# Optimization experiments

Hardware: AMD Instinct MI355X
Metric: run time of the kernel (lower is better)

The kernel has to match this reference:

```python
import math
import jax, jax.numpy as jnp
from jax import lax

D_MODEL = 1024
BATCH = 8
SEQ = 8192
DEPTH = 4
DEC_BATCH = 8
DEC_SEQ = 64
PAST_LEN = 1024

CHUNK = 64
N_META = 16
N_HEADS = 8
HEAD_DIM = 64
HD2 = 2 * HEAD_DIM
ATTN_WIDTH = N_HEADS * HD2
N_BUCKETS = 32
MAX_DISTANCE = 128
POOL_WINDOWS = (2, 4, 8, 16)
N_POOL_GROUPS = len(POOL_WINDOWS)
POOL_GROUP = D_MODEL // N_POOL_GROUPS
POOL_STATE = max(POOL_WINDOWS) - 1
D_FF = 4 * D_MODEL
N_ATTN_LAYERS = (DEPTH + 1) // 2
N_POOL_LAYERS = DEPTH // 2
Q_BLOCK = 128
EPS = 1e-6
SUBLN_EPS = 1e-5
NEG_INF = -1e30


def rms_norm(x, g, eps=EPS):
    xf = x.astype(jnp.float32)
    y = xf * lax.rsqrt(jnp.mean(xf * xf, axis=-1, keepdims=True) + eps)
    return (y * g.astype(jnp.float32)).astype(x.dtype)


def t5_bucket(rel):
    nb = N_BUCKETS // 2
    max_exact = nb // 2
    ret = jnp.where(rel > 0, nb, 0)
    n = jnp.abs(rel)
    nf = jnp.maximum(n, 1).astype(jnp.float32)
    large = max_exact + (jnp.log(nf / max_exact) / math.log(MAX_DISTANCE / max_exact)
                         * (nb - max_exact)).astype(jnp.int32)
    large = jnp.minimum(large, nb - 1)
    return ret + jnp.where(n < max_exact, n, large)


def rel_bias(q_pos, k_pos, table):
    bucket = t5_bucket(k_pos[None, :] - q_pos[:, None])
    return jnp.transpose(table[bucket].astype(jnp.float32), (2, 0, 1))


def diff_lambda(lq1, lk1, lq2, lk2, lam_init):
    f32 = lambda a: a.astype(jnp.float32)
    return (jnp.exp(jnp.sum(f32(lq1) * f32(lk1))) - jnp.exp(jnp.sum(f32(lq2) * f32(lk2)))
            + lam_init)


def qkv_proj(h, w_qkv):
    B, L, _ = h.shape
    qkv = jnp.einsum('bld,de->ble', h, w_qkv).reshape(B, L, 3, N_HEADS, HD2)
    return qkv[:, :, 0], qkv[:, :, 1], qkv[:, :, 2]


def diff_attend(q, k, v, bias, mask, lam, subln_g, lam_init):
    scale = HEAD_DIM ** -0.5
    s1 = jnp.einsum('bqhd,bkhd->bhqk', q[..., :HEAD_DIM], k[..., :HEAD_DIM]).astype(jnp.float32) * scale + bias
    s2 = jnp.einsum('bqhd,bkhd->bhqk', q[..., HEAD_DIM:], k[..., HEAD_DIM:]).astype(jnp.float32) * scale + bias
    s1 = jnp.where(mask, s1, NEG_INF)
    s2 = jnp.where(mask, s2, NEG_INF)
    p = jax.nn.softmax(s1, axis=-1) - lam * jax.nn.softmax(s2, axis=-1)
    o = jnp.einsum('bhqk,bkhd->bqhd', p.astype(v.dtype), v)
    o = rms_norm(o, subln_g, SUBLN_EPS) * (1.0 - lam_init)
    B, Lq = q.shape[:2]
    return o.reshape(B, Lq, ATTN_WIDTH)


def attend_rows(q, k_new, v_new, prev_k, prev_v, prev_pos, pos0, lam, subln_g, lam_init, rel_table):
    B, L = q.shape[:2]
    P = prev_k.shape[1]
    k_all = jnp.concatenate([jnp.broadcast_to(prev_k, (B,) + prev_k.shape[1:]), k_new], axis=1)
    v_all = jnp.concatenate([jnp.broadcast_to(prev_v, (B,) + prev_v.shape[1:]), v_new], axis=1)
    k_pos = jnp.concatenate([prev_pos.astype(jnp.int32), pos0 + jnp.arange(L, dtype=jnp.int32)])
    k_chunk = jnp.concatenate([jnp.full((P,), -1, jnp.int32), jnp.arange(L, dtype=jnp.int32) // CHUNK])

    def block(q_blk, start):
        idx = start + jnp.arange(q_blk.shape[1], dtype=jnp.int32)
        mask = k_chunk[None, :] <= (idx // CHUNK)[:, None]
        bias = rel_bias(pos0 + idx, k_pos, rel_table)
        return diff_attend(q_blk, k_all, v_all, bias, mask, lam, subln_g, lam_init)

    if L > Q_BLOCK:
        nblk = L // Q_BLOCK
        qb = q.reshape(B, nblk, Q_BLOCK, N_HEADS, HD2).swapaxes(0, 1)
        o = lax.map(lambda a: block(a[0], a[1] * Q_BLOCK), (qb, jnp.arange(nblk, dtype=jnp.int32)))
        return o.swapaxes(0, 1).reshape(B, L, ATTN_WIDTH)
    return block(q, 0)


def pool_mix(ext, n_prev, w_pool, scale):
    B, T, _ = ext.shape
    h = ext[:, n_prev:]
    L = T - n_prev
    c = jnp.cumsum(ext.astype(jnp.float32), axis=1)
    cnt = jnp.arange(1, T + 1, dtype=jnp.float32)[None, :, None]
    means = []
    for g, w in enumerate(POOL_WINDOWS):
        cg = c[..., g * POOL_GROUP:(g + 1) * POOL_GROUP]
        lower = jnp.pad(cg, ((0, 0), (w, 0), (0, 0)))[:, :T]
        means.append((cg - lower) / jnp.minimum(cnt, w))
    pooled = jnp.concatenate(means, axis=-1)[:, n_prev:]
    d = (pooled - h.astype(jnp.float32)).astype(ext.dtype).reshape(B, L, N_POOL_GROUPS, POOL_GROUP)
    y = jnp.einsum('blgc,gce->blge', d, w_pool).reshape(B, L, D_MODEL)
    return y * scale


def sq_relu_mlp(h, w_up, w_down):
    u = jnp.einsum('bld,df->blf', h, w_up)
    return jnp.einsum('blf,fd->bld', jnp.square(jax.nn.relu(u)), w_down)


def trunk(x, prev_k, prev_v, prev_pos, pos0, pool_prev, state_only_last,
          rel_table, norm_mix_pre, norm_mix_post, norm_ffn_pre, norm_ffn_post,
          w_qkv, lambda_q1, lambda_k1, lambda_q2, lambda_k2, subln_g, w_o,
          w_pool, pool_scale, w_up, w_down):
    ks, vs, tails = [], [], []
    for i in range(DEPTH):
        h = rms_norm(x, norm_mix_pre[i])
        last_state_only = state_only_last and i == DEPTH - 1
        if i % 2 == 0:
            a = i // 2
            q, k, v = qkv_proj(h, w_qkv[a])
            ks.append(k)
            vs.append(v)
            if last_state_only:
                break
            lam_init = 0.8 - 0.6 * math.exp(-0.3 * i)
            lam = diff_lambda(lambda_q1[a], lambda_k1[a], lambda_q2[a], lambda_k2[a], lam_init)
            o = attend_rows(q, k, v, prev_k[a], prev_v[a], prev_pos, pos0, lam, subln_g[a], lam_init, rel_table)
            y = jnp.einsum('ble,ed->bld', o, w_o[a])
        else:
            p = i // 2
            prev = pool_prev[p]
            ext = jnp.concatenate([jnp.broadcast_to(prev, (h.shape[0],) + prev.shape[1:]), h], axis=1)
            tails.append(ext[:, -POOL_STATE:])
            if last_state_only:
                break
            y = pool_mix(ext, prev.shape[1], w_pool[p], pool_scale[p])
        x = x + rms_norm(y, norm_mix_post[i])
        x = x + rms_norm(sq_relu_mlp(rms_norm(x, norm_ffn_pre[i]), w_up[i], w_down[i]), norm_ffn_post[i])
    return x, ks, vs, tails


def setup_inputs(seed: int = 0) -> dict:
    key = jax.random.key(seed)
    ks = jax.random.split(key, 24)
    n = lambda k, s, sc: jax.random.normal(k, s, jnp.float32) * sc
    return {
        "x_prompt": n(ks[0], (BATCH, SEQ, D_MODEL), 1.0),
        "x_sample": n(ks[1], (DEC_BATCH, DEC_SEQ, D_MODEL), 1.0),
        "cache_k": n(ks[2], (N_ATTN_LAYERS, DEC_BATCH, PAST_LEN, N_HEADS, HD2), 1.0),
        "cache_v": n(ks[3], (N_ATTN_LAYERS, DEC_BATCH, PAST_LEN, N_HEADS, HD2), 1.0),
        "state_pool": n(ks[4], (N_POOL_LAYERS, DEC_BATCH, POOL_STATE, D_MODEL), 1.0),
        "meta_tokens": n(ks[5], (N_META, D_MODEL), 1.0),
        "rel_bias_table": n(ks[6], (N_BUCKETS, N_HEADS), 0.5),
        "norm_mix_pre": 1.0 + n(ks[7], (DEPTH, D_MODEL), 0.05),
        "norm_mix_post": 1.0 + n(ks[8], (DEPTH, D_MODEL), 0.05),
        "norm_ffn_pre": 1.0 + n(ks[9], (DEPTH, D_MODEL), 0.05),
        "norm_ffn_post": 1.0 + n(ks[10], (DEPTH, D_MODEL), 0.05),
        "w_qkv": n(ks[11], (N_ATTN_LAYERS, D_MODEL, 3 * ATTN_WIDTH), D_MODEL ** -0.5),
        "lambda_q1": n(ks[12], (N_ATTN_LAYERS, HEAD_DIM), 0.1),
        "lambda_k1": n(ks[13], (N_ATTN_LAYERS, HEAD_DIM), 0.1),
        "lambda_q2": n(ks[14], (N_ATTN_LAYERS, HEAD_DIM), 0.1),
        "lambda_k2": n(ks[15], (N_ATTN_LAYERS, HEAD_DIM), 0.1),
        "subln_g": 1.0 + n(ks[16], (N_ATTN_LAYERS, HD2), 0.05),
        "w_o": n(ks[17], (N_ATTN_LAYERS, ATTN_WIDTH, D_MODEL), ATTN_WIDTH ** -0.5),
        "w_pool": n(ks[18], (N_POOL_LAYERS, N_POOL_GROUPS, POOL_GROUP, POOL_GROUP), POOL_GROUP ** -0.5),
        "pool_scale": 1.0 + n(ks[19], (N_POOL_LAYERS, D_MODEL), 0.1),
        "w_up": n(ks[20], (DEPTH, D_MODEL, D_FF), D_MODEL ** -0.5),
        "w_down": n(ks[21], (DEPTH, D_FF, D_MODEL), D_FF ** -0.5),
    }


def reference(x_prompt, x_sample, cache_k, cache_v, state_pool, meta_tokens, rel_bias_table,
              norm_mix_pre, norm_mix_post, norm_ffn_pre, norm_ffn_post, w_qkv,
              lambda_q1, lambda_k1, lambda_q2, lambda_k2, subln_g, w_o, w_pool, pool_scale,
              w_up, w_down):
    weights = (rel_bias_table, norm_mix_pre, norm_mix_post, norm_ffn_pre, norm_ffn_post,
               w_qkv, lambda_q1, lambda_k1, lambda_q2, lambda_k2, subln_g, w_o,
               w_pool, pool_scale, w_up, w_down)
    mdt = meta_tokens.dtype

    empty_kv = [jnp.zeros((1, 0, N_HEADS, HD2), mdt) for _ in range(N_ATTN_LAYERS)]
    empty_pool = [jnp.zeros((1, 0, D_MODEL), mdt) for _ in range(N_POOL_LAYERS)]
    _, meta_k, meta_v, meta_tail = trunk(meta_tokens[None], empty_kv, empty_kv,
                                         jnp.zeros((0,), jnp.int32), 0, empty_pool, True, *weights)

    y_prompt, k_p, v_p, tail_p = trunk(x_prompt, meta_k, meta_v, jnp.arange(N_META, dtype=jnp.int32),
                                       N_META, meta_tail, False, *weights)

    past = cache_k.shape[2]
    bd = x_sample.shape[0]
    prev_k_s = [jnp.concatenate([jnp.broadcast_to(meta_k[a], (bd,) + meta_k[a].shape[1:]), cache_k[a]], axis=1)
                for a in range(N_ATTN_LAYERS)]
    prev_v_s = [jnp.concatenate([jnp.broadcast_to(meta_v[a], (bd,) + meta_v[a].shape[1:]), cache_v[a]], axis=1)
                for a in range(N_ATTN_LAYERS)]
    prev_pos_s = jnp.concatenate([jnp.arange(N_META, dtype=jnp.int32) - N_META,
                                  jnp.arange(past, dtype=jnp.int32)])
    y_sample, k_s, v_s, tail_s = trunk(x_sample, prev_k_s, prev_v_s, prev_pos_s, past,
                                       [state_pool[p] for p in range(N_POOL_LAYERS)], False, *weights)

    bp = x_prompt.shape[0]
    k_prompt = jnp.stack([jnp.concatenate([jnp.broadcast_to(meta_k[a], (bp,) + meta_k[a].shape[1:]), k_p[a]], axis=1)
                          for a in range(N_ATTN_LAYERS)])
    v_prompt = jnp.stack([jnp.concatenate([jnp.broadcast_to(meta_v[a], (bp,) + meta_v[a].shape[1:]), v_p[a]], axis=1)
                          for a in range(N_ATTN_LAYERS)])
    pool_prompt = jnp.stack(tail_p)
    k_sample = jnp.stack(k_s)
    v_sample = jnp.stack(v_s)
    pool_sample = jnp.stack(tail_s)
    return (y_prompt, y_sample, k_prompt, v_prompt, pool_prompt, k_sample, v_sample, pool_sample)
```

## Files before the change

### kernel.hip

```cpp
#include <hip/hip_runtime.h>
#include <hip/hip_cooperative_groups.h>
#include <hip/hip_bf16.h>
#include <cstdio>
#include <cstdint>
namespace cg = cooperative_groups;
namespace pg8 {
#define PG8_LAS __attribute__((address_space(3)))
typedef unsigned short bf16_t;
typedef short bf16x8 __attribute__((ext_vector_type(8)));
typedef float f32x4 __attribute__((ext_vector_type(4)));
typedef unsigned u32x4 __attribute__((ext_vector_type(4)));
constexpr int BM = 256, BK = 64, HALF = 128, HTB = HALF * BK * 2  , STAGE_BYTES = 8 * HTB, NXCD = 8, WGM = 8;

__host__ __device__ __forceinline__ int lds_byte(int r, int c) { const int st = (r >> 4) * 2 + (c >> 5), rr = r & 15, cc = c & 31, ob = rr * 64 + cc * 2; return st * 1024 + (ob ^ (((ob >> 9) & 1) << 5)); }
__host__ __device__ __forceinline__ void stage_rc(int b, int& R, int& C) { const int st = b / 1024, sb = b % 1024, swz = sb ^ (((sb >> 9) & 1) << 5); R = (st >> 1) * 16 + swz / 64; C = (st & 1) * 32 + (swz % 64) / 2; }
__host__ __device__ __forceinline__ int perm32(int rho) { const int n = rho >> 4, i = rho & 15; return 8 * (i >> 2) + 4 * n + (i & 3); }

struct Unit { int pm, pn; };
struct Gemm { const bf16_t* A; const bf16_t* Bt; int M, N, K, lda, ldb, acs; };

struct StaticOrder {
    int nM, nN, nwg, G, c;
    __host__ __device__ void init(int M, int N, int G_, int c_) { nM = M / BM; nN = N / BM; nwg = nM * nN; G = G_; c = c_; }
    __host__ __device__ bool next(int i, Unit& u) const {
        const long L = (long)i * G + c; if (L >= nwg) return false;
        int wgid = (int)L; { const int q = nwg / NXCD, r = nwg % NXCD, xcd = wgid % NXCD, off = wgid / NXCD; wgid = (xcd < r ? xcd * (q + 1) : r * (q + 1) + (xcd - r) * q) + off; }
        const int nig = WGM * nN, gid = wgid / nig, fm = gid * WGM, gsz = (nM - fm) < WGM ? (nM - fm) : WGM;
        u.pm = fm + ((wgid % nig) % gsz); u.pn = (wgid % nig) / gsz; return true;
    }
    __device__ __forceinline__ void a_ready(const Unit&) const {}
    __device__ __forceinline__ void done(const Unit&) const {}
};

__device__ __forceinline__ unsigned cvt_pk_bf16(float lo, float hi) { unsigned r; asm volatile("v_cvt_pk_bf16_f32 %0, %1, %2" : "=v"(r) : "v"(lo), "v"(hi)); return r; }
template <int ACT  > struct EpiBf16 {
    static constexpr bool PERM = true, AFTER_DRAIN = false;
    bf16_t* O; int ldc;
    __device__ __forceinline__ void operator()(const f32x4 (&acc)[2][2][4][2], const Unit& u, int wr, int wc, int fr, int fq) const {
        asm volatile("" : "+v"(fr), "+v"(fq));
        const int row0 = u.pm * BM + wr * 64 + fr; const int col0 = u.pn * BM + wc * 32 + 8 * fq;
#pragma unroll
        for (int ai = 0; ai < 2; ++ai)
#pragma unroll
            for (int m = 0; m < 4; ++m) { bf16_t* rowp = O + (size_t)(row0 + ai * HALF + m * 16) * ldc + col0;
#pragma unroll
                for (int bj = 0; bj < 2; ++bj) { f32x4 v0 = acc[ai][bj][m][0], v1 = acc[ai][bj][m][1];
                    if (ACT == 2) {
#pragma unroll
                        for (int e = 0; e < 4; ++e) { float a = fmaxf(v0[e], 0.f), b = fmaxf(v1[e], 0.f); v0[e] = a * a; v1[e] = b * b; } }
                    u32x4 w; w.x = cvt_pk_bf16(v0[0], v0[1]); w.y = cvt_pk_bf16(v0[2], v0[3]); w.z = cvt_pk_bf16(v1[0], v1[1]); w.w = cvt_pk_bf16(v1[2], v1[3]);
                    *(u32x4*)(rowp + bj * HALF) = w; } }
    }
};
struct EpiQKV {
    static constexpr bool PERM = true, AFTER_DRAIN = false;
    unsigned char* ws; float* out; int a;
    __device__ __forceinline__ void operator()(const f32x4 (&acc)[2][2][4][2], const Unit& u, int wr, int wc, int fr, int fq) const {
        const size_t MiB_ = 1u << 20;
        asm volatile("" : "+v"(fr), "+v"(fq));
        const int t3 = u.pn >> 2; const int colb = (u.pn & 3) * 256 + wc * 32 + 8 * fq;
        bf16_t* X; float* Fp = nullptr; int rbase, jump = 0, s0 = 0; float sc = 1.f;
        if (t3 == 0) { X = (bf16_t*)(ws + 213 * MiB_); rbase = u.pm * BM; sc = 0.125f * 1.4426950408889634f; }
        else if (u.pm < 256) { const int b = u.pm >> 5; rbase = b * 8208 + 16 + (u.pm & 31) * 256; X = (bf16_t*)(ws + (t3 == 1 ? 473 : 602) * MiB_);
            Fp = out + (t3 == 1 ? (size_t)67633152 : (size_t)202113024) + (size_t)a * 8 * 8208 * 1024 + (size_t)rbase * 1024; }
        else if (u.pm < 258) { s0 = (u.pm - 256) * 256; rbase = 1040 + s0; jump = 1040; X = (bf16_t*)(ws + (t3 == 1 ? 731 : 767) * MiB_) + (size_t)a * (9 * MiB_);
            Fp = out + (t3 == 1 ? (size_t)336838656 : (size_t)337887232) + (size_t)a * 512 * 1024 + (size_t)s0 * 1024; }
// ... 2 lines not shown
        for (int ai = 0; ai < 2; ++ai)
#pragma unroll
            for (int m = 0; m < 4; ++m) { const int rit = ai * HALF + wr * 64 + m * 16 + fr;
                bf16_t* xr = X + (unsigned)((rbase + rit + ((s0 + rit) >> 6) * jump) * 1024 + colb); float* fr_ = Fp + (unsigned)(rit * 1024 + colb);
#pragma unroll
                for (int bj = 0; bj < 2; ++bj) { const f32x4 v0 = acc[ai][bj][m][0], v1 = acc[ai][bj][m][1]; const f32x4 s0v = v0 * sc, s1v = v1 * sc;
                    u32x4 w; w.x = cvt_pk_bf16(s0v[0], s0v[1]); w.y = cvt_pk_bf16(s0v[2], s0v[3]); w.z = cvt_pk_bf16(s1v[0], s1v[1]); w.w = cvt_pk_bf16(s1v[2], s1v[3]);
                    *(u32x4*)(xr + bj * HALF) = w;
                    if (t3 != 0) { *(f32x4*)(fr_ + bj * HALF) = v0; *(f32x4*)(fr_ + bj * HALF + 4) = v1; } } }
    }
};
template <class Epi, class Sched, bool ALIGN_EPI = false, bool SP2 = false>
__device__ __forceinline__ void gemm_phase(PG8_LAS unsigned char* lds, const Gemm g, const Sched& S, const Epi& E, const int tid_in) {
    int tid_ = tid_in; asm volatile("" : "+v"(tid_));
    const int tid = tid_, wid = __builtin_amdgcn_readfirstlane(tid >> 6), lane = tid & 63, wr = wid >> 2, wc = wid & 3, fr = lane & 15, fq = lane >> 4;
    const int K = g.K, nt = K / BK;
    unsigned voffA[2], voffB[2];
#pragma unroll
    for (int i = 0; i < 2; ++i) { int R, C; stage_rc(tid * 16 + i * 8192, R, C); const int Rb = Epi::PERM ? ((R & ~31) + perm32(R & 31)) : R;
        voffA[i] = (unsigned)(R * g.lda + C) * 2u; voffB[i] = (unsigned)(Rb * g.ldb + C) * 2u; }
    const size_t kstep = (size_t)(BK * 2);
    const size_t hstepA = (size_t)HALF * g.lda * 2, hstepB = (size_t)HALF * g.ldb * 2;
    const size_t tstepA = 2 * hstepA, tstepB = 2 * hstepB;
    const unsigned ldsw = (unsigned)wid * 1024u;
    const int aoff = lds_byte(wr * 64 + fr, fq * 8), boff = lds_byte(wc * 32 + fr, fq * 8);
#define PG8_SA(b, h) (((b) * 2 + (h)) * HTB)
#define PG8_SB(b, h) ((4 + (b) * 2 + (h)) * HTB)
#define PG8_STAGE(bufoff, gbase, voff) do { _Pragma("unroll") for (int _i = 0; _i < 2; ++_i) \
        __builtin_amdgcn_global_load_lds((const unsigned*)((const char*)(gbase) + (voff)[_i]), (PG8_LAS unsigned*)(lds + (bufoff) + ldsw + _i * 8192), 16, 0, 0); } while (0)
#define PG8_LDA(dst, b, h) do { _Pragma("unroll") for (int m = 0; m < 4; ++m) _Pragma("unroll") for (int k = 0; k < 2; ++k) dst[m][k] = *(const PG8_LAS bf16x8*)(lds + PG8_SA(b, h) + aoff + m * 2048 + k * 1024); } while (0)
#define PG8_LDB(dst, b, h) do { _Pragma("unroll") for (int n = 0; n < 2; ++n) _Pragma("unroll") for (int k = 0; k < 2; ++k) dst[n][k] = *(const PG8_LAS bf16x8*)(lds + PG8_SB(b, h) + boff + n * 2048 + k * 1024); } while (0)
// ... 3 lines not shown
#define PG8_WAIT_L(n) asm volatile("s_waitcnt lgkmcnt(" #n ")" ::: "memory")
#define PG8_BAR __builtin_amdgcn_s_barrier()
#define PG8_SCHED __builtin_amdgcn_sched_barrier(0)
    Unit cur, nxt; int ui = 0;
    if (!S.next(0, cur)) return;
    f32x4 acc[2][2][4][2];
#pragma unroll
    for (int a = 0; a < 2; ++a)
#pragma unroll
        for (int b = 0; b < 2; ++b)
#pragma unroll
            for (int m = 0; m < 4; ++m)
#pragma unroll
                for (int n = 0; n < 2; ++n) acc[a][b][m][n] = (f32x4){0.f, 0.f, 0.f, 0.f};
    bf16x8 At[4][2], B0[2][2], B1[2][2];
    const char* cA = (const char*)g.A + (size_t)cur.pm * tstepA + (size_t)cur.pn * g.acs; const char* cB = (const char*)g.Bt + (size_t)cur.pn * tstepB;
    S.a_ready(cur);
    if constexpr (SP2) {
        PG8_STAGE(PG8_SB(0, 0), cB, voffB); PG8_STAGE(PG8_SB(0, 1), cB + hstepB, voffB); PG8_STAGE(PG8_SA(0, 0), cA, voffA); PG8_STAGE(PG8_SA(0, 1), cA + hstepA, voffA);
        if (wr == 1) PG8_BAR;
        PG8_WAIT_V(2); PG8_BAR;
        PG8_STAGE(PG8_SB(1, 0), cB + kstep, voffB); PG8_STAGE(PG8_SA(1, 0), cA + kstep, voffA); PG8_STAGE(PG8_SB(1, 1), cB + hstepB + kstep, voffB);
        PG8_WAIT_V(6); PG8_BAR;
    } else {
        PG8_STAGE(PG8_SB(0, 0), cB, voffB); PG8_STAGE(PG8_SA(0, 0), cA, voffA); PG8_STAGE(PG8_SB(0, 1), cB + hstepB, voffB); PG8_STAGE(PG8_SA(0, 1), cA + hstepA, voffA);
        if (wr == 1) PG8_BAR;
        PG8_WAIT_V(4); PG8_BAR;
        PG8_STAGE(PG8_SB(1, 0), cB + kstep, voffB); PG8_STAGE(PG8_SA(1, 0), cA + kstep, voffA); PG8_STAGE(PG8_SB(1, 1), cB + hstepB + kstep, voffB);
        PG8_WAIT_V(6); PG8_BAR;
    }
    for (;;) {
        const bool has_next = S.next(ui + 1, nxt);
        const char* nA = has_next ? (const char*)g.A + (size_t)nxt.pm * tstepA + (size_t)nxt.pn * g.acs : cA; const char* nB = has_next ? (const char*)g.Bt + (size_t)nxt.pn * tstepB : cB;
        for (int t = 0; t < nt; t += 2) {
            const bool last = (t == nt - 2);
            const char* a1 = cA + (size_t)(t + 1) * kstep;
            const char* a2 = last ? nA : cA + (size_t)(t + 2) * kstep; const char* b2 = last ? nB : cB + (size_t)(t + 2) * kstep;
            const char* a3 = a2 + kstep; const char* b3 = b2 + kstep;
            if (last && has_next) S.a_ready(nxt);
            if constexpr (SP2) {
            PG8_LDB(B0, 0, 0); PG8_LDB(B1, 0, 1); PG8_SCHED; PG8_LDA(At, 0, 0); PG8_STAGE(PG8_SA(1, 1), a1 + hstepA, voffA);
            PG8_WAIT_V(8); PG8_WAIT_L(0); PG8_BAR; PG8_MMA(0, 0, At, B0); PG8_MMA(0, 1, At, B1); PG8_BAR; PG8_SCHED;
            PG8_LDA(At, 0, 1); PG8_STAGE(PG8_SB(0, 0), b2, voffB); PG8_STAGE(PG8_SB(0, 1), b2 + hstepB, voffB); PG8_STAGE(PG8_SA(0, 0), a2, voffA);
            PG8_WAIT_V(8); PG8_WAIT_L(0); PG8_BAR; PG8_MMA(1, 0, At, B0); PG8_MMA(1, 1, At, B1); PG8_BAR; PG8_SCHED;
            PG8_LDB(B0, 1, 0); PG8_LDB(B1, 1, 1); PG8_SCHED; PG8_LDA(At, 1, 0); PG8_STAGE(PG8_SA(0, 1), a2 + hstepA, voffA);
            PG8_WAIT_V(8); PG8_WAIT_L(0); PG8_BAR; PG8_MMA(0, 0, At, B0); PG8_MMA(0, 1, At, B1); PG8_BAR; PG8_SCHED;
            PG8_LDA(At, 1, 1); PG8_STAGE(PG8_SB(1, 0), b3, voffB); PG8_STAGE(PG8_SB(1, 1), b3 + hstepB, voffB); PG8_STAGE(PG8_SA(1, 0), a3, voffA);
            PG8_WAIT_V(8); PG8_WAIT_L(0); PG8_BAR; PG8_MMA(1, 0, At, B0); PG8_MMA(1, 1, At, B1); PG8_BAR; PG8_SCHED;
// ... 55 lines not shown
typedef float f32x2 __attribute__((ext_vector_type(2)));
typedef float f32x16 __attribute__((ext_vector_type(16)));
typedef short bf16x8 __attribute__((ext_vector_type(8)));
typedef short s16x4 __attribute__((ext_vector_type(4)));
constexpr int D = 1024, FF = 4096, NH = 8;
constexpr int ROW_S = 65536, ROW_M = 66048, ROWS_VALID = 66064, MPAD = 66304;
constexpr int EXT_P = 8208, EXT_S = 1104;
constexpr float LOG2E = 1.4426950408889634f;
constexpr float QSCALE = 0.125f * LOG2E;
constexpr float EPS = 1e-6f, SUBLN_EPS = 1e-5f;
constexpr size_t OFF_YP = 0, OFF_YS = 67108864, OFF_KP = OFF_YS + 524288, OFF_VP = OFF_KP + 134479872, OFF_PP = OFF_VP + 134479872,
                 OFF_KS = OFF_PP + 245760, OFF_VS = OFF_KS + 1048576, OFF_PS = OFF_VS + 1048576, OUT_TOTAL = OFF_PS + 245760;
constexpr size_t MiB = 1u << 20;
constexpr size_t WS_WQKV = 1 * MiB, WS_WO = 13 * MiB, WS_WPOOL = 17 * MiB, WS_WUP = 18 * MiB, WS_WDN = 50 * MiB, WS_XM = 82 * MiB,
                 WS_XN = 83 * MiB, WS_QB = 213 * MiB, WS_YB = 343 * MiB, WS_KX = 473 * MiB, WS_VX = 602 * MiB, WS_KXS = 731 * MiB, WS_VXS = 767 * MiB,
                 WS_KXM = 803 * MiB, WS_VXM = 804 * MiB, WS_U = 805 * MiB, WS_MFK = 1323 * MiB, WS_MFV = 1324 * MiB, WS_END = 1325 * MiB;
constexpr size_t KXS_LAYER = 18 * MiB / 2;
constexpr int LDS_BYTES = 147456;
constexpr int NSTEPS = 27;
#ifndef ONE_LAUNCH
#define ONE_LAUNCH 1
#endif

__device__ __forceinline__ unsigned f2bf(float f) { unsigned u = __builtin_bit_cast(unsigned, f); return (u + 0x7fffu + ((u >> 16) & 1u)) >> 16; }
__device__ __forceinline__ unsigned pk2(float lo, float hi) { return f2bf(lo) | (f2bf(hi) << 16); }
__device__ __forceinline__ float bflo(unsigned w) { return __builtin_bit_cast(float, w << 16); }
__device__ __forceinline__ float bfhi(unsigned w) { return __builtin_bit_cast(float, w & 0xffff0000u); }
__device__ __forceinline__ float wave_sum(float v) {
#pragma unroll
    for (int o = 1; o < 64; o <<= 1) v += __shfl_xor(v, o);
    return v;
// ... 44 lines not shown
#pragma unroll
        for (int r4 = 0; r4 < 4; ++r4) { const int it = min(it0 + r4 * NGW, 32767); const int j = it & 1023, b = (it >> 10) & 7, kv = (it >> 13) & 1, a = it >> 14;
            const float* src = (kv ? A.in[3] : A.in[2]) + ((size_t)(a * 8 + b) * 1024 + j) * D;
#pragma unroll
            for (int q = 0; q < 4; ++q) v[r4][q] = *(const f32x4*)(src + 4 * F.lane + 256 * q); }
#pragma unroll
        for (int r4 = 0; r4 < 4; ++r4) { const int it = it0 + r4 * NGW; if (it < 32768) { const int j = it & 1023, b = (it >> 10) & 7, kv = (it >> 13) & 1, a = it >> 14;
            bf16* dst = (bf16*)(F.ws + (kv ? WS_VXS : WS_KXS)) + (size_t)a * KXS_LAYER + (size_t)(b * EXT_S + 16 + j) * D;
#pragma unroll
            for (int q = 0; q < 4; ++q) { u32x2 w; w.x = pk2(v[r4][q].x, v[r4][q].y); w.y = pk2(v[r4][q].z, v[r4][q].w); *(u32x2*)(dst + 4 * F.lane + 256 * q) = w; } } }
    }
    const float* g = A.in[7];
    for (int row = ROWS_VALID + gw; row < MPAD; row += NGW) { bf16* xn = (bf16*)(F.ws + WS_XN) + (size_t)row * D;
#pragma unroll
        for (int q = 0; q < 4; ++q) *(u32x2*)(xn + 4 * F.lane + 256 * q) = (u32x2){0u, 0u}; }
    for (int row0 = gw; row0 < ROWS_VALID; row0 += 4 * NGW) {
        f32x4 v[4][4]; float ss[4];
#pragma unroll
        for (int j = 0; j < 4; ++j) { const float* x = xin_row(A, min(row0 + j * NGW, ROWS_VALID - 1)); ss[j] = 0.f;
#pragma unroll
            for (int q = 0; q < 4; ++q) v[j][q] = *(const f32x4*)(x + 4 * F.lane + 256 * q); }
#pragma unroll
        for (int j = 0; j < 4; ++j) {
#pragma unroll
            for (int q = 0; q < 4; ++q) ss[j] += v[j][q].x * v[j][q].x + v[j][q].y * v[j][q].y + v[j][q].z * v[j][q].z + v[j][q].w * v[j][q].w; }
#pragma unroll
        for (int o = 1; o < 64; o <<= 1) {
#pragma unroll
            for (int j = 0; j < 4; ++j) ss[j] += __shfl_xor(ss[j], o); }
#pragma unroll
        for (int j = 0; j < 4; ++j) { const int row = row0 + j * NGW; const float r = 1.0f / sqrtf(ss[j] * (1.f / D) + EPS); bf16* xn = (bf16*)(F.ws + WS_XN) + (size_t)row * D;
#pragma unroll
            for (int q = 0; q < 4; ++q) { const f32x4 gg = *(const f32x4*)(g + 4 * F.lane + 256 * q); u32x2 w; w.x = pk2(v[j][q].x * r * gg.x, v[j][q].y * r * gg.y); w.y = pk2(v[j][q].z * r * gg.z, v[j][q].w * r * gg.w);
                if (row < ROWS_VALID) *(u32x2*)(xn + 4 * F.lane + 256 * q) = w; } }
    }
}
__device__ __forceinline__ void fin_phase(ArgsRef A, Frame& F, bool from_inputs, const float* gpost, const float* gnext) {
    { const int t_ = mk_tid(F.wave); F.tid = t_; F.lane = t_ & 63; }
    constexpr int FR = 4;
    const int gw = F.vcu * 8 + F.wave, NGW = F.G * 8;
    const bf16* YB = (const bf16*)(F.ws + WS_YB);
    const int lo4 = 4 * F.lane;
    for (int row0 = gw; row0 < ROWS_VALID; row0 += NGW * FR) {
        f32x4 yv[FR][4], xv[FR][4]; float ss[FR];
#pragma unroll
        for (int j = 0; j < FR; ++j) { const int row = min(row0 + j * NGW, ROWS_VALID - 1); const bf16* y = YB + (size_t)row * D; const float* xi = from_inputs ? xin_row(A, row) : xres_row(F, row); ss[j] = 0.f;
#pragma unroll
            for (int q = 0; q < 4; ++q) { const u32x2 w = *(const u32x2*)(y + lo4 + 256 * q); yv[j][q] = (f32x4){bflo(w.x), bfhi(w.x), bflo(w.y), bfhi(w.y)}; xv[j][q] = *(const f32x4*)(xi + lo4 + 256 * q); } }
#pragma unroll
        for (int j = 0; j < FR; ++j) {
#pragma unroll
            for (int q = 0; q < 4; ++q) ss[j] += yv[j][q].x * yv[j][q].x + yv[j][q].y * yv[j][q].y + yv[j][q].z * yv[j][q].z + yv[j][q].w * yv[j][q].w; }
#pragma unroll
        for (int o = 1; o < 64; o <<= 1) {
#pragma unroll
            for (int j = 0; j < FR; ++j) ss[j] += __shfl_xor(ss[j], o); }
        float s2[FR];
#pragma unroll
        for (int j = 0; j < FR; ++j) { const int row = row0 + j * NGW; const float r = 1.0f / sqrtf(ss[j] * (1.f / D) + EPS); s2[j] = 0.f;
#pragma unroll
            for (int q = 0; q < 4; ++q) { const f32x4 gg = *(const f32x4*)(gpost + lo4 + 256 * q); xv[j][q] = xv[j][q] + yv[j][q] * r * gg;
                if (row < ROWS_VALID) *(f32x4*)(xres_row(F, row) + lo4 + 256 * q) = xv[j][q];
                s2[j] += xv[j][q].x * xv[j][q].x + xv[j][q].y * xv[j][q].y + xv[j][q].z * xv[j][q].z + xv[j][q].w * xv[j][q].w; } }
        if (gnext) {
#pragma unroll
            for (int o = 1; o < 64; o <<= 1) {
#pragma unroll
                for (int j = 0; j < FR; ++j) s2[j] += __shfl_xor(s2[j], o); }
#pragma unroll
            for (int j = 0; j < FR; ++j) { const int row = row0 + j * NGW; const float r2 = 1.0f / sqrtf(s2[j] * (1.f / D) + EPS); bf16* xn = (bf16*)(F.ws + WS_XN) + (size_t)row * D;
#pragma unroll
                for (int q = 0; q < 4; ++q) { const f32x4 gg = *(const f32x4*)(gnext + lo4 + 256 * q); u32x2 w; w.x = pk2(xv[j][q].x * r2 * gg.x, xv[j][q].y * r2 * gg.y); w.y = pk2(xv[j][q].z * r2 * gg.z, xv[j][q].w * r2 * gg.w);
                    if (row < ROWS_VALID) *(u32x2*)(xn + lo4 + 256 * q) = w; } }
        }
    }
}
__device__ __forceinline__ f32x2 pool_h(ArgsRef A, const Frame& F, int grp, int b, int t, int col, int p) {
    const bf16* XN = (const bf16*)(F.ws + WS_XN);
    if (t >= 0) { const int row = grp == 0 ? b * 8192 + t : grp == 1 ? ROW_S + b * 64 + t : ROW_M + t; const unsigned w = *(const unsigned*)(XN + (size_t)row * D + col); return (f32x2){bflo(w), bfhi(w)}; }
    if (grp == 0) { const unsigned w = *(const unsigned*)(XN + (size_t)(ROW_M + 16 + t) * D + col); return (f32x2){bflo(w), bfhi(w)}; }
    if (grp == 1) return *(const f32x2*)(A.in[4] + ((size_t)(p * 8 + b) * 15 + 15 + t) * D + col);
    return (f32x2){0.f, 0.f};
}
__device__ __forceinline__ void pool_phase(ArgsRef A, Frame& F, int p) {
    { const int t_ = mk_tid(F.wave); F.tid = t_; F.lane = t_ & 63; }
    bf16* DB = (bf16*)(F.ws + WS_QB);
    const int col = 2 * F.tid, w = 2 << (col >> 8);
    for (int it = F.vcu; it < 2065; it += F.G) {
        int grp, b, t0, nr;
// ... 119 lines not shown
            mx = max3f(mx, mx2, C0[15]); mx = fmaxf(mx, C1[15]); \
            mx = swapmax(mx); \
            if (__any(mx > THR || (t == 0 && mx < -THR))) { const float dl = (t == 0) ? mx : fmaxf(mx, 0.f); m += dl; const float f = (t == 0) ? 1.f : __builtin_amdgcn_exp2f(-dl); l *= f; \
                _Pragma("unroll") for (int r = 0; r < 16; ++r) { C0[r] -= dl; C1[r] -= dl; } \
                _Pragma("unroll") for (int i = 0; i < 4; ++i) _Pragma("unroll") for (int r = 0; r < 16; ++r) O[i][r] *= f; } \
        } \
        ATT_SB(); \
        if (t + 1 < NT) ATT_QK(N0, N1, cur ? OFF_K0 : OFF_K1); \
        ATT_SB(); \
        { \
            constexpr unsigned vb_ = (unsigned)(cur ? OFF_V1 : OFF_V0); \
            s16x4 vA[4][2], vB[4][2]; \
            ATT_VLD(vA, 0); \
            ATT_SB(); \
            float ls = 0.f; \
            _Pragma("unroll") for (int r = 0; r < 16; ++r) { C0[r] = __builtin_amdgcn_exp2f(C0[r]); C1[r] = __builtin_amdgcn_exp2f(C1[r]); ls += C0[r] + C1[r]; } \
            l += ls; \
            ATT_SB(); \
            ATT_VLD(vB, 1); ATT_SB(); ATT_PV(vA, 0, C0, C1); ATT_SB(); \
            ATT_VLD(vA, 2); ATT_SB(); ATT_PV(vB, 1, C0, C1); ATT_SB(); \
            ATT_VLD(vB, 3); ATT_SB(); ATT_PV(vA, 2, C0, C1); ATT_SB(); \
            ATT_PV(vB, 3, C0, C1); \
        } \
        ATT_WAITBAR(); } while (0)
    ATT_QK(SA0, SA1, OFF_K0);
    ATT_WAITBAR();
    for (int tt = 0; tt < NT; tt += 2) { ATT_STEP(SA0, SA1, SB0, SB1, tt, 0); if (tt + 1 < NT) ATT_STEP(SB0, SB1, SA0, SA1, tt + 1, 1); }
#undef ATT_STEP
#undef ATT_QK
#undef ATT_VLD
#undef ATT_PV
// ... 127 lines not shown
__device__ __forceinline__ void run_step(ArgsRef args, const int step, const int wv) {
    extern __shared__ __attribute__((aligned(16))) unsigned char lds_raw[];
    Frame F;
    F.lds = (LAS unsigned char*)lds_raw; F.tid = 0; F.lane = 0; F.wave = wv;
    F.G = gridDim.x; { const int bx = blockIdx.x; F.vcu = (F.G % 8 == 0) ? (bx % 8) * (F.G / 8) + bx / 8 : bx; }
    F.out = args.out; F.ws = args.ws;
    bf16* XN = (bf16*)(F.ws + WS_XN); bf16* QB = (bf16*)(F.ws + WS_QB); bf16* YB = (bf16*)(F.ws + WS_YB); bf16* U = (bf16*)(F.ws + WS_U);
    int layer = 0, k = -1;
    if (step > 0) { const int s = step - 1; if (s < 7) { layer = 0; k = s; } else if (s < 13) { layer = 1; k = s - 7; } else if (s < 20) { layer = 2; k = s - 13; } else { layer = 3; k = s - 20; } }
    const bool attn = (layer & 1) == 0; const int a = layer >> 1;
    int type;
    if (step == 0) type = 0; else if (attn) type = k == 0 ? 1 : k == 1 ? 2 : k == 2 ? 4 : k == 3 ? 5 : k == 4 ? 6 : k == 5 ? 7 : 8;
    else type = k == 0 ? 3 : k == 1 ? 4 : k == 2 ? 5 : k == 3 ? 6 : k == 4 ? 7 : 8;
    if (type == 0) prologue(args, F);
    else if (type == 1) {
        pg8::Gemm g{XN, (const bf16*)(F.ws + WS_WQKV) + (size_t)a * 3072 * D, MPAD, 3072, D, D, D, 0}; pg8::StaticOrder S; S.init(MPAD, 3072, F.G, (int)blockIdx.x);
        pg8::EpiQKV E{F.ws, F.out, a};
        pg8::gemm_phase<pg8::EpiQKV, pg8::StaticOrder, true, true>(F.lds, g, S, E, mk_tid(F.wave));
    } else if (type == 2) { att::attn_phase(args, F, a); }
    else if (type == 3) { pool_phase(args, F, a); }
    else if (type == 4 || type == 7) {
        pg8::Gemm g;
        if (type == 7) g = pg8::Gemm{U, (const bf16*)(F.ws + WS_WDN) + (size_t)layer * D * FF, MPAD, D, FF, FF, FF, 0};
        else if (attn) g = pg8::Gemm{XN, (const bf16*)(F.ws + WS_WO) + (size_t)a * D * D, MPAD, D, D, D, D, 0};
        else g = pg8::Gemm{QB, (const bf16*)(F.ws + WS_WPOOL) + (size_t)a * 4 * 65536, MPAD, D, 256, D, 256, 512};
        pg8::StaticOrder S; S.init(MPAD, D, F.G, (int)blockIdx.x);
        pg8::EpiBf16<0> E{YB, D};
        pg8::gemm_phase<pg8::EpiBf16<0>, pg8::StaticOrder, true, true>(F.lds, g, S, E, mk_tid(F.wave));
    } else if (type == 5) { fin_phase(args, F, layer == 0, args.in[8] + layer * D, args.in[9] + layer * D); }
    else if (type == 6) {
        pg8::Gemm g{XN, (const bf16*)(F.ws + WS_WUP) + (size_t)layer * D * FF, MPAD, FF, D, D, D, 0}; pg8::StaticOrder S; S.init(MPAD, FF, F.G, (int)blockIdx.x);
        pg8::EpiBf16<2> E{U, FF};
        pg8::gemm_phase<pg8::EpiBf16<2>, pg8::StaticOrder, true, true>(F.lds, g, S, E, mk_tid(F.wave));
    } else { fin_phase(args, F, false, args.in[10] + layer * D, layer < 3 ? args.in[7] + (layer + 1) * D : nullptr); }
}
__global__ void __launch_bounds__(512, 2) fwd_kernel(Args args_) {
    const int lo = args_.lo, hi = args_.hi;
    const int wv = __builtin_amdgcn_readfirstlane((int)threadIdx.x >> 6);
    extern __shared__ __attribute__((aligned(16))) unsigned char lds_raw[];
    volatile LAS unsigned* bst = (volatile LAS unsigned*)((LAS unsigned char*)lds_raw + 131072);
    if (threadIdx.x < 2) bst[threadIdx.x] = 0u;
    __syncthreads();
    XcdBarrier bar = xcd_barrier_post((unsigned*)args_.ws + 4096, bst);
    int probe_rep = 0; (void)probe_rep;
    for (int step = lo; step < hi; ++step) {
        const __attribute__((address_space(4))) Args* ap = (const __attribute__((address_space(4))) Args*)__builtin_amdgcn_kernarg_segment_ptr();
        asm volatile("" : "+s"(ap));
        run_step(*ap, step, wv);
#if defined(PROBE_MASK)
        {
            int ty = 0; if (step > 0) { const int s = step - 1; const int k = s < 7 ? s : s < 13 ? s - 7 : s < 20 ? s - 13 : s - 20; const bool at = (s < 7) || (s >= 13 && s < 20);
                ty = at ? (k == 0 ? 1 : k == 1 ? 2 : k == 2 ? 4 : k == 3 ? 5 : k == 4 ? 6 : k == 5 ? 7 : 8) : (k == 0 ? 3 : k == 1 ? 4 : k == 2 ? 5 : k == 3 ? 6 : k == 4 ? 7 : 8); }
            if (((PROBE_MASK >> ty) & 1) && !probe_rep) { probe_rep = 1; --step; __syncthreads(); continue; }
            probe_rep = 0; }
#endif
        if (step + 1 < hi) { if (step == lo) { __threadfence(); cg::this_grid().sync(); } else xcd_barrier(bar); }
    }
}

extern "C" void kernel_launch(void* const* d_in, const int* in_sizes, int n_in, void* d_out, int out_size, void* d_ws, size_t ws_size, hipStream_t stream) {
    static int grid = 0;
    if (grid == 0) {
        if (n_in != 22 || (size_t)out_size != OUT_TOTAL || ws_size < WS_END) { fprintf(stderr, "kernel_launch: unexpected shapes n_in %d out %d ws %zu\n", n_in, out_size, ws_size); grid = -1; return; }
        int dev = 0, cus = 0, per_cu = 0;
        hipGetDevice(&dev); hipDeviceGetAttribute(&cus, hipDeviceAttributeMultiprocessorCount, dev);
        hipFuncSetAttribute((const void*)fwd_kernel, hipFuncAttributeMaxDynamicSharedMemorySize, LDS_BYTES);
        hipOccupancyMaxActiveBlocksPerMultiprocessor(&per_cu, (const void*)fwd_kernel, 512, LDS_BYTES);
        if (per_cu < 1) { fprintf(stderr, "kernel_launch: occupancy query says %d blocks/CU\n", per_cu); per_cu = 1; }
        (void)hipGetLastError();
        grid = cus;
    }
// ... 17 lines not shown
```

Measured before the change: 11.51 ms.

## Split-K the small decode-row tail of output GEMMs and partition finalize rows per CU

Adds a TailOrder scheduler that handles the main M tiles normally and then processes the three extra sample/meta row tiles (pm 256-258) with split-K: 16 splits for the MLP down-projection and 4 for the attention output projection. Partial sums go to a new fp32 workspace and are summed in fin_phase. The point is to spread the short tail across many CUs instead of leaving a few CUs to finish full-K tiles alone. fin_phase and the norm prologue now give each CU a contiguous block of rows, and tail rows get their own per-row reduction path. In exchange it adds extra fp32 traffic for the partials, a larger workspace, and more reduction work in the finalize phase.

```diff
diff --git a/kernel.hip b/kernel.hip
--- a/kernel.hip
+++ b/kernel.hip
@@ -16,26 +16,37 @@
 __host__ __device__ __forceinline__ void stage_rc(int b, int& R, int& C) { const int st = b / 1024, sb = b % 1024, swz = sb ^ (((sb >> 9) & 1) << 5); R = (st >> 1) * 16 + swz / 64; C = (st & 1) * 32 + (swz % 64) / 2; }
 __host__ __device__ __forceinline__ int perm32(int rho) { const int n = rho >> 4, i = rho & 15; return 8 * (i >> 2) + 4 * n + (i & 3); }
 
-struct Unit { int pm, pn; };
+struct Unit { int pm, pn, ko, nt, sp; };
 struct Gemm { const bf16_t* A; const bf16_t* Bt; int M, N, K, lda, ldb, acs; };
 
 struct StaticOrder {
-    int nM, nN, nwg, G, c;
-    __host__ __device__ void init(int M, int N, int G_, int c_) { nM = M / BM; nN = N / BM; nwg = nM * nN; G = G_; c = c_; }
+    int nM, nN, nwg, G, c, ntf;
+    __host__ __device__ void init(int M, int N, int G_, int c_, int K) { nM = M / BM; nN = N / BM; nwg = nM * nN; G = G_; c = c_; ntf = K / BK; }
     __host__ __device__ bool next(int i, Unit& u) const {
         const long L = (long)i * G + c; if (L >= nwg) return false;
         int wgid = (int)L; { const int q = nwg / NXCD, r = nwg % NXCD, xcd = wgid % NXCD, off = wgid / NXCD; wgid = (xcd < r ? xcd * (q + 1) : r * (q + 1) + (xcd - r) * q) + off; }
         const int nig = WGM * nN, gid = wgid / nig, fm = gid * WGM, gsz = (nM - fm) < WGM ? (nM - fm) : WGM;
-        u.pm = fm + ((wgid % nig) % gsz); u.pn = (wgid % nig) / gsz; return true;
+        u.pm = fm + ((wgid % nig) % gsz); u.pn = (wgid % nig) / gsz; u.ko = 0; u.nt = ntf; u.sp = 0; return true;
     }
     __device__ __forceinline__ void a_ready(const Unit&) const {}
     __device__ __forceinline__ void done(const Unit&) const {}
 };
+struct TailOrder {
+    StaticOrder mn; int KS, kc;
+    __host__ __device__ void init(int N, int G_, int c_, int K, int KS_) { mn.init(65536, N, G_, c_, K); KS = KS_; kc = K / KS_; }
+    __host__ __device__ bool next(int i, Unit& u) const {
+        const long L = (long)i * mn.G + mn.c; if (L < mn.nwg) return mn.next(i, u);
+        const int Lt = (int)(L - mn.nwg); if (Lt >= 3 * mn.nN * KS) return false;
+        const int tile = Lt / KS, ks = Lt - tile * KS; u.pm = 256 + tile / mn.nN; u.pn = tile % mn.nN; u.ko = ks * kc; u.nt = kc / BK; u.sp = KS > 1 ? ks + 1 : 0; return true;
+    }
+    __device__ __forceinline__ void a_ready(const Unit&) const {}
+    __device__ __forceinline__ void done(const Unit&) const {}
+};
 
 __device__ __forceinline__ unsigned cvt_pk_bf16(float lo, float hi) { unsigned r; asm volatile("v_cvt_pk_bf16_f32 %0, %1, %2" : "=v"(r) : "v"(lo), "v"(hi)); return r; }
 template <int ACT  > struct EpiBf16 {
     static constexpr bool PERM = true, AFTER_DRAIN = false;
-    bf16_t* O; int ldc;
+    bf16_t* O; int ldc; float* yf;
     __device__ __forceinline__ void operator()(const f32x4 (&acc)[2][2][4][2], const Unit& u, int wr, int wc, int fr, int fq) const {
         asm volatile("" : "+v"(fr), "+v"(fq));
         const int row0 = u.pm * BM + wr * 64 + fr; const int col0 = u.pn * BM + wc * 32 + 8 * fq;
@@ -48,8 +59,10 @@
                     if (ACT == 2) {
 #pragma unroll
                         for (int e = 0; e < 4; ++e) { float a = fmaxf(v0[e], 0.f), b = fmaxf(v1[e], 0.f); v0[e] = a * a; v1[e] = b * b; } }
-                    u32x4 w; w.x = cvt_pk_bf16(v0[0], v0[1]); w.y = cvt_pk_bf16(v0[2], v0[3]); w.z = cvt_pk_bf16(v1[0], v1[1]); w.w = cvt_pk_bf16(v1[2], v1[3]);
-                    *(u32x4*)(rowp + bj * HALF) = w; } }
+                    if (u.sp) { float* yr = yf + ((size_t)(u.sp - 1) * 768 + (size_t)(row0 + ai * HALF + m * 16 - 65536)) * 1024 + col0 + bj * HALF;
+                        *(f32x4*)yr = v0; *(f32x4*)(yr + 4) = v1; }
+                    else { u32x4 w; w.x = cvt_pk_bf16(v0[0], v0[1]); w.y = cvt_pk_bf16(v0[2], v0[3]); w.z = cvt_pk_bf16(v1[0], v1[1]); w.w = cvt_pk_bf16(v1[2], v1[3]);
+                    *(u32x4*)(rowp + bj * HALF) = w; } } }
     }
 };
 struct EpiQKV {
@@ -82,7 +95,7 @@
 __device__ __forceinline__ void gemm_phase(PG8_LAS unsigned char* lds, const Gemm g, const Sched& S, const Epi& E, const int tid_in) {
     int tid_ = tid_in; asm volatile("" : "+v"(tid_));
     const int tid = tid_, wid = __builtin_amdgcn_readfirstlane(tid >> 6), lane = tid & 63, wr = wid >> 2, wc = wid & 3, fr = lane & 15, fq = lane >> 4;
-    const int K = g.K, nt = K / BK;
+    const int K = g.K; (void)K;
     unsigned voffA[2], voffB[2];
 #pragma unroll
     for (int i = 0; i < 2; ++i) { int R, C; stage_rc(tid * 16 + i * 8192, R, C); const int Rb = Epi::PERM ? ((R & ~31) + perm32(R & 31)) : R;
@@ -116,7 +129,7 @@
 #pragma unroll
                 for (int n = 0; n < 2; ++n) acc[a][b][m][n] = (f32x4){0.f, 0.f, 0.f, 0.f};
     bf16x8 At[4][2], B0[2][2], B1[2][2];
-    const char* cA = (const char*)g.A + (size_t)cur.pm * tstepA + (size_t)cur.pn * g.acs; const char* cB = (const char*)g.Bt + (size_t)cur.pn * tstepB;
+    const char* cA = (const char*)g.A + (size_t)cur.pm * tstepA + (size_t)cur.pn * g.acs + (size_t)cur.ko * 2; const char* cB = (const char*)g.Bt + (size_t)cur.pn * tstepB + (size_t)cur.ko * 2;
     S.a_ready(cur);
     if constexpr (SP2) {
         PG8_STAGE(PG8_SB(0, 0), cB, voffB); PG8_STAGE(PG8_SB(0, 1), cB + hstepB, voffB); PG8_STAGE(PG8_SA(0, 0), cA, voffA); PG8_STAGE(PG8_SA(0, 1), cA + hstepA, voffA);
@@ -133,7 +146,8 @@
     }
     for (;;) {
         const bool has_next = S.next(ui + 1, nxt);
-        const char* nA = has_next ? (const char*)g.A + (size_t)nxt.pm * tstepA + (size_t)nxt.pn * g.acs : cA; const char* nB = has_next ? (const char*)g.Bt + (size_t)nxt.pn * tstepB : cB;
+        const char* nA = has_next ? (const char*)g.A + (size_t)nxt.pm * tstepA + (size_t)nxt.pn * g.acs + (size_t)nxt.ko * 2 : cA; const char* nB = has_next ? (const char*)g.Bt + (size_t)nxt.pn * tstepB + (size_t)nxt.ko * 2 : cB;
+        const int nt = cur.nt;
         for (int t = 0; t < nt; t += 2) {
             const bool last = (t == nt - 2);
             const char* a1 = cA + (size_t)(t + 1) * kstep;
@@ -219,7 +233,7 @@
 constexpr size_t MiB = 1u << 20;
 constexpr size_t WS_WQKV = 1 * MiB, WS_WO = 13 * MiB, WS_WPOOL = 17 * MiB, WS_WUP = 18 * MiB, WS_WDN = 50 * MiB, WS_XM = 82 * MiB,
                  WS_XN = 83 * MiB, WS_QB = 213 * MiB, WS_YB = 343 * MiB, WS_KX = 473 * MiB, WS_VX = 602 * MiB, WS_KXS = 731 * MiB, WS_VXS = 767 * MiB,
-                 WS_KXM = 803 * MiB, WS_VXM = 804 * MiB, WS_U = 805 * MiB, WS_MFK = 1323 * MiB, WS_MFV = 1324 * MiB, WS_END = 1325 * MiB;
+                 WS_KXM = 803 * MiB, WS_VXM = 804 * MiB, WS_U = 805 * MiB, WS_MFK = 1323 * MiB, WS_MFV = 1324 * MiB, WS_YF = 1325 * MiB, WS_END = 1373 * MiB;
 constexpr size_t KXS_LAYER = 18 * MiB / 2;
 constexpr int LDS_BYTES = 147456;
 constexpr int NSTEPS = 27;
@@ -294,10 +308,11 @@
     for (int row = ROWS_VALID + gw; row < MPAD; row += NGW) { bf16* xn = (bf16*)(F.ws + WS_XN) + (size_t)row * D;
 #pragma unroll
         for (int q = 0; q < 4; ++q) *(u32x2*)(xn + 4 * F.lane + 256 * q) = (u32x2){0u, 0u}; }
-    for (int row0 = gw; row0 < ROWS_VALID; row0 += 4 * NGW) {
+    const int RPC = (ROWS_VALID + F.G - 1) / F.G, rbeg = F.vcu * RPC, rend = min(rbeg + RPC, ROWS_VALID);
+    for (int row0 = rbeg + F.wave; row0 < rend; row0 += 32) {
         f32x4 v[4][4]; float ss[4];
 #pragma unroll
-        for (int j = 0; j < 4; ++j) { const float* x = xin_row(A, min(row0 + j * NGW, ROWS_VALID - 1)); ss[j] = 0.f;
+        for (int j = 0; j < 4; ++j) { const float* x = xin_row(A, min(row0 + j * 8, ROWS_VALID - 1)); ss[j] = 0.f;
 #pragma unroll
             for (int q = 0; q < 4; ++q) v[j][q] = *(const f32x4*)(x + 4 * F.lane + 256 * q); }
 #pragma unroll
@@ -309,24 +324,27 @@
 #pragma unroll
             for (int j = 0; j < 4; ++j) ss[j] += __shfl_xor(ss[j], o); }
 #pragma unroll
-        for (int j = 0; j < 4; ++j) { const int row = row0 + j * NGW; const float r = 1.0f / sqrtf(ss[j] * (1.f / D) + EPS); bf16* xn = (bf16*)(F.ws + WS_XN) + (size_t)row * D;
+        for (int j = 0; j < 4; ++j) { const int row = row0 + j * 8; const float r = 1.0f / sqrtf(ss[j] * (1.f / D) + EPS); bf16* xn = (bf16*)(F.ws + WS_XN) + (size_t)row * D;
 #pragma unroll
             for (int q = 0; q < 4; ++q) { const f32x4 gg = *(const f32x4*)(g + 4 * F.lane + 256 * q); u32x2 w; w.x = pk2(v[j][q].x * r * gg.x, v[j][q].y * r * gg.y); w.y = pk2(v[j][q].z * r * gg.z, v[j][q].w * r * gg.w);
-                if (row < ROWS_VALID) *(u32x2*)(xn + 4 * F.lane + 256 * q) = w; } }
-    }
-}
-__device__ __forceinline__ void fin_phase(ArgsRef A, Frame& F, bool from_inputs, const float* gpost, const float* gnext) {
+                if (row < rend) *(u32x2*)(xn + 4 * F.lane + 256 * q) = w; } }
+    }
+}
+__device__ __forceinline__ void fin_phase(ArgsRef A, Frame& F, bool from_inputs, const int nks  , const float* gpost, const float* gnext) {
     { const int t_ = mk_tid(F.wave); F.tid = t_; F.lane = t_ & 63; }
     constexpr int FR = 4;
     const int gw = F.vcu * 8 + F.wave, NGW = F.G * 8;
     const bf16* YB = (const bf16*)(F.ws + WS_YB);
     const int lo4 = 4 * F.lane;
-    for (int row0 = gw; row0 < ROWS_VALID; row0 += NGW * FR) {
+    const int RPC = (ROW_S + F.G - 1) / F.G, rbeg = F.vcu * RPC, rend = min(rbeg + RPC, ROW_S);
+    for (int row0 = rbeg + F.wave; row0 < rend; row0 += 8 * FR) {
         f32x4 yv[FR][4], xv[FR][4]; float ss[FR];
 #pragma unroll
-        for (int j = 0; j < FR; ++j) { const int row = min(row0 + j * NGW, ROWS_VALID - 1); const bf16* y = YB + (size_t)row * D; const float* xi = from_inputs ? xin_row(A, row) : xres_row(F, row); ss[j] = 0.f;
-#pragma unroll
-            for (int q = 0; q < 4; ++q) { const u32x2 w = *(const u32x2*)(y + lo4 + 256 * q); yv[j][q] = (f32x4){bflo(w.x), bfhi(w.x), bflo(w.y), bfhi(w.y)}; xv[j][q] = *(const f32x4*)(xi + lo4 + 256 * q); } }
+        for (int j = 0; j < FR; ++j) { const int row = min(row0 + j * 8, ROWS_VALID - 1); const bf16* y = YB + (size_t)row * D; const float* xi = from_inputs ? xin_row(A, row) : xres_row(F, row); ss[j] = 0.f;
+#pragma unroll
+            for (int q = 0; q < 4; ++q) {
+                { const u32x2 w = *(const u32x2*)(y + lo4 + 256 * q); yv[j][q] = (f32x4){bflo(w.x), bfhi(w.x), bflo(w.y), bfhi(w.y)}; }
+                xv[j][q] = *(const f32x4*)(xi + lo4 + 256 * q); } }
 #pragma unroll
         for (int j = 0; j < FR; ++j) {
 #pragma unroll
@@ -337,10 +355,10 @@
             for (int j = 0; j < FR; ++j) ss[j] += __shfl_xor(ss[j], o); }
         float s2[FR];
 #pragma unroll
-        for (int j = 0; j < FR; ++j) { const int row = row0 + j * NGW; const float r = 1.0f / sqrtf(ss[j] * (1.f / D) + EPS); s2[j] = 0.f;
+        for (int j = 0; j < FR; ++j) { const int row = row0 + j * 8; const float r = 1.0f / sqrtf(ss[j] * (1.f / D) + EPS); s2[j] = 0.f;
 #pragma unroll
             for (int q = 0; q < 4; ++q) { const f32x4 gg = *(const f32x4*)(gpost + lo4 + 256 * q); xv[j][q] = xv[j][q] + yv[j][q] * r * gg;
-                if (row < ROWS_VALID) *(f32x4*)(xres_row(F, row) + lo4 + 256 * q) = xv[j][q];
+                if (row < rend) *(f32x4*)(xres_row(F, row) + lo4 + 256 * q) = xv[j][q];
                 s2[j] += xv[j][q].x * xv[j][q].x + xv[j][q].y * xv[j][q].y + xv[j][q].z * xv[j][q].z + xv[j][q].w * xv[j][q].w; } }
         if (gnext) {
 #pragma unroll
@@ -348,11 +366,28 @@
 #pragma unroll
                 for (int j = 0; j < FR; ++j) s2[j] += __shfl_xor(s2[j], o); }
 #pragma unroll
-            for (int j = 0; j < FR; ++j) { const int row = row0 + j * NGW; const float r2 = 1.0f / sqrtf(s2[j] * (1.f / D) + EPS); bf16* xn = (bf16*)(F.ws + WS_XN) + (size_t)row * D;
+            for (int j = 0; j < FR; ++j) { const int row = row0 + j * 8; const float r2 = 1.0f / sqrtf(s2[j] * (1.f / D) + EPS); bf16* xn = (bf16*)(F.ws + WS_XN) + (size_t)row * D;
 #pragma unroll
                 for (int q = 0; q < 4; ++q) { const f32x4 gg = *(const f32x4*)(gnext + lo4 + 256 * q); u32x2 w; w.x = pk2(xv[j][q].x * r2 * gg.x, xv[j][q].y * r2 * gg.y); w.y = pk2(xv[j][q].z * r2 * gg.z, xv[j][q].w * r2 * gg.w);
-                    if (row < ROWS_VALID) *(u32x2*)(xn + lo4 + 256 * q) = w; } }
+                    if (row < rend) *(u32x2*)(xn + lo4 + 256 * q) = w; } }
         }
+    }
+    for (int row = ROW_S + gw; row < ROWS_VALID; row += NGW) {
+        const float* xi = from_inputs ? xin_row(A, row) : xres_row(F, row); float* xo = xres_row(F, row);
+        f32x4 yv[4], xv[4]; float ss = 0.f;
+#pragma unroll
+        for (int q = 0; q < 4; ++q) {
+            if (nks == 0) { const u32x2 w = *(const u32x2*)(YB + (size_t)row * D + lo4 + 256 * q); yv[q] = (f32x4){bflo(w.x), bfhi(w.x), bflo(w.y), bfhi(w.y)}; }
+            else { const float* yf = (const float*)(F.ws + WS_YF) + (size_t)(row - ROW_S) * D + lo4 + 256 * q; yv[q] = *(const f32x4*)yf; for (int k = 1; k < nks; ++k) yv[q] += *(const f32x4*)(yf + (size_t)k * 768 * D); }
+            xv[q] = *(const f32x4*)(xi + lo4 + 256 * q); ss += yv[q].x * yv[q].x + yv[q].y * yv[q].y + yv[q].z * yv[q].z + yv[q].w * yv[q].w; }
+        const float r = 1.0f / sqrtf(wave_sum(ss) * (1.f / D) + EPS); float s2 = 0.f;
+#pragma unroll
+        for (int q = 0; q < 4; ++q) { const f32x4 gg = *(const f32x4*)(gpost + lo4 + 256 * q); xv[q] = xv[q] + yv[q] * r * gg; *(f32x4*)(xo + lo4 + 256 * q) = xv[q];
+            s2 += xv[q].x * xv[q].x + xv[q].y * xv[q].y + xv[q].z * xv[q].z + xv[q].w * xv[q].w; }
+        if (gnext) { const float r2 = 1.0f / sqrtf(wave_sum(s2) * (1.f / D) + EPS); bf16* xn = (bf16*)(F.ws + WS_XN) + (size_t)row * D;
+#pragma unroll
+            for (int q = 0; q < 4; ++q) { const f32x4 gg = *(const f32x4*)(gnext + lo4 + 256 * q); u32x2 w; w.x = pk2(xv[q].x * r2 * gg.x, xv[q].y * r2 * gg.y); w.y = pk2(xv[q].z * r2 * gg.z, xv[q].w * r2 * gg.w);
+                *(u32x2*)(xn + lo4 + 256 * q) = w; } }
     }
 }
 __device__ __forceinline__ f32x2 pool_h(ArgsRef A, const Frame& F, int grp, int b, int t, int col, int p) {
@@ -502,7 +537,7 @@
             ATT_VLD(vA, 0); \
             ATT_SB(); \
             float ls = 0.f; \
-            _Pragma("unroll") for (int r = 0; r < 16; ++r) { C0[r] = __builtin_amdgcn_exp2f(C0[r]); C1[r] = __builtin_amdgcn_exp2f(C1[r]); ls += C0[r] + C1[r]; } \
+            _Pragma("unroll") for (int r = 0; r < 16; ++r) { C0[r] = __builtin_amdgcn_exp2f(C0[r]); C1[r] = __builtin_amdgcn_exp2f(C1[r]); ls += C0[r]; ls += C1[r]; } \
             l += ls; \
             ATT_SB(); \
             ATT_VLD(vB, 1); ATT_SB(); ATT_PV(vA, 0, C0, C1); ATT_SB(); \
@@ -660,7 +695,7 @@
     else type = k == 0 ? 3 : k == 1 ? 4 : k == 2 ? 5 : k == 3 ? 6 : k == 4 ? 7 : 8;
     if (type == 0) prologue(args, F);
     else if (type == 1) {
-        pg8::Gemm g{XN, (const bf16*)(F.ws + WS_WQKV) + (size_t)a * 3072 * D, MPAD, 3072, D, D, D, 0}; pg8::StaticOrder S; S.init(MPAD, 3072, F.G, (int)blockIdx.x);
+        pg8::Gemm g{XN, (const bf16*)(F.ws + WS_WQKV) + (size_t)a * 3072 * D, MPAD, 3072, D, D, D, 0}; pg8::StaticOrder S; S.init(MPAD, 3072, F.G, (int)blockIdx.x, D);
         pg8::EpiQKV E{F.ws, F.out, a};
         pg8::gemm_phase<pg8::EpiQKV, pg8::StaticOrder, true, true>(F.lds, g, S, E, mk_tid(F.wave));
     } else if (type == 2) { att::attn_phase(args, F, a); }
@@ -670,15 +705,15 @@
         if (type == 7) g = pg8::Gemm{U, (const bf16*)(F.ws + WS_WDN) + (size_t)layer * D * FF, MPAD, D, FF, FF, FF, 0};
         else if (attn) g = pg8::Gemm{XN, (const bf16*)(F.ws + WS_WO) + (size_t)a * D * D, MPAD, D, D, D, D, 0};
         else g = pg8::Gemm{QB, (const bf16*)(F.ws + WS_WPOOL) + (size_t)a * 4 * 65536, MPAD, D, 256, D, 256, 512};
-        pg8::StaticOrder S; S.init(MPAD, D, F.G, (int)blockIdx.x);
-        pg8::EpiBf16<0> E{YB, D};
-        pg8::gemm_phase<pg8::EpiBf16<0>, pg8::StaticOrder, true, true>(F.lds, g, S, E, mk_tid(F.wave));
-    } else if (type == 5) { fin_phase(args, F, layer == 0, args.in[8] + layer * D, args.in[9] + layer * D); }
+        pg8::TailOrder S; S.init(D, F.G, (int)blockIdx.x, g.K, type == 7 ? 16 : (attn ? 4 : 1));
+        pg8::EpiBf16<0> E{YB, D, (float*)(F.ws + WS_YF)};
+        pg8::gemm_phase<pg8::EpiBf16<0>, pg8::TailOrder, true, true>(F.lds, g, S, E, mk_tid(F.wave));
+    } else if (type == 5) { fin_phase(args, F, layer == 0, attn ? 4 : 0, args.in[8] + layer * D, args.in[9] + layer * D); }
     else if (type == 6) {
-        pg8::Gemm g{XN, (const bf16*)(F.ws + WS_WUP) + (size_t)layer * D * FF, MPAD, FF, D, D, D, 0}; pg8::StaticOrder S; S.init(MPAD, FF, F.G, (int)blockIdx.x);
-        pg8::EpiBf16<2> E{U, FF};
+        pg8::Gemm g{XN, (const bf16*)(F.ws + WS_WUP) + (size_t)layer * D * FF, MPAD, FF, D, D, D, 0}; pg8::StaticOrder S; S.init(MPAD, FF, F.G, (int)blockIdx.x, D);
+        pg8::EpiBf16<2> E{U, FF, nullptr};
         pg8::gemm_phase<pg8::EpiBf16<2>, pg8::StaticOrder, true, true>(F.lds, g, S, E, mk_tid(F.wave));
-    } else { fin_phase(args, F, false, args.in[10] + layer * D, layer < 3 ? args.in[7] + (layer + 1) * D : nullptr); }
+    } else { fin_phase(args, F, false, 16, args.in[10] + layer * D, layer < 3 ? args.in[7] + (layer + 1) * D : nullptr); }
 }
 __global__ void __launch_bounds__(512, 2) fwd_kernel(Args args_) {
     const int lo = args_.lo, hi = args_.hi;
@@ -700,7 +735,11 @@
             if (((PROBE_MASK >> ty) & 1) && !probe_rep) { probe_rep = 1; --step; __syncthreads(); continue; }
             probe_rep = 0; }
 #endif
-        if (step + 1 < hi) { if (step == lo) { __threadfence(); cg::this_grid().sync(); } else xcd_barrier(bar); }
+        if (step + 1 < hi) { if (step == lo) { __threadfence(); cg::this_grid().sync(); } else { xcd_barrier(bar);
+#if defined(PROBE_BAR2)
+ xcd_barrier(bar);
+#endif
+ } }
     }
 }
 
```

Measured after the change: 11.12 ms. -3.4%, faster.
